# Optimization experiments

Hardware: AMD Instinct MI355X
Metric: run time of the kernel (lower is better)

Reference implementation:

```python
"""Two layers of a hybrid causal decoder trunk with parallel head groups (Hymba-style).

Each layer (sandwich RMSNorm around every sub-layer, post-norm output added to the residual):
  h = h + 1/2 * postnorm(SwiGLU_1(prenorm(h)))                      # macaron half-step FFN
  z = prenorm(h) @ W_in  -> columns split among three mixers:
        A: stick-breaking attention, 6 heads x 128 (strictly causal, no positions)
        B: S5 diagonal complex SSM, 512 channels = 32 groups x 16, 64-dim complex state per group, GELU+GLU
        C: differential attention, 6 heads (q/k 2x64, v 128) + shared T5 relative bias
  h = h + postnorm(concat(A, B, C) @ W_out)
  h = h + 1/2 * postnorm(SwiGLU_2(prenorm(h)))                      # macaron half-step FFN

Input x: (BATCH, SEQ, D_MODEL) float32. Output: (BATCH, SEQ, D_MODEL).
"""
import math
import jax, jax.numpy as jnp
from jax import lax

D_MODEL = 2048
BATCH = 4
SEQ = 2048
DEPTH = 2

HEAD_DIM = 128
SB_HEADS = 6
SB_WIDTH = SB_HEADS * HEAD_DIM
SSM_CH_PER_GROUP = 16
SSM_GROUPS = 32
SSM_WIDTH = SSM_GROUPS * SSM_CH_PER_GROUP
SSM_STATE = 64
DIFF_HEADS = 6
DIFF_QK_DIM = HEAD_DIM // 2
DIFF_QK_WIDTH = DIFF_HEADS * 2 * DIFF_QK_DIM
DIFF_WIDTH = DIFF_HEADS * HEAD_DIM
MIX_WIDTH = SB_WIDTH + SSM_WIDTH + DIFF_WIDTH
IN_SPLIT_SIZES = (SB_WIDTH, SB_WIDTH, SB_WIDTH, SSM_WIDTH, DIFF_QK_WIDTH, DIFF_QK_WIDTH, DIFF_WIDTH)
IN_COLS = 3 * SB_WIDTH + SSM_WIDTH + 2 * DIFF_QK_WIDTH + DIFF_WIDTH
D_FF = 5632
FFN_RESIDUAL_WEIGHT = 0.5
NUM_BUCKETS = 32
MAX_DISTANCE = 128
Q_BLOCK = 128
NORM_EPS = 1e-6
DT_MIN = 1e-3
DT_MAX = 1e-1


def rms_norm(x, g):
    xf = x.astype(jnp.float32)
    y = xf * lax.rsqrt(jnp.mean(xf * xf, axis=-1, keepdims=True) + NORM_EPS)
    return (y * g.astype(jnp.float32)).astype(x.dtype)


def swiglu(x, w_gate, w_up, w_down):
    return (jax.nn.silu(x @ w_gate) * (x @ w_up)) @ w_down


def split_heads(t, n_heads, d):
    b, s, _ = t.shape
    return t.reshape(b, s, n_heads, d).transpose(0, 2, 1, 3)


def to_blocks(t):
    b, h, s, d = t.shape
    return jnp.moveaxis(t.reshape(b, h, s // Q_BLOCK, Q_BLOCK, d), 2, 0)


def from_blocks(t):
    nb, b, h, q, d = t.shape
    return jnp.transpose(t, (1, 0, 3, 2, 4)).reshape(b, nb * q, h * d)


def t5_bucket(q_pos, k_pos):
    n = jnp.maximum(q_pos[:, None] - k_pos[None, :], 0)
    max_exact = NUM_BUCKETS // 2
    nf = jnp.maximum(n, 1).astype(jnp.float32)
    large = max_exact + (jnp.log(nf / max_exact) / math.log(MAX_DISTANCE / max_exact)
                         * (NUM_BUCKETS - max_exact)).astype(jnp.int32)
    large = jnp.minimum(large, NUM_BUCKETS - 1)
    return jnp.where(n < max_exact, n, large)


def stick_breaking_attention(q, k, v):
    s = q.shape[2]
    scale = 1.0 / math.sqrt(HEAD_DIM)
    k_pos = jnp.arange(s, dtype=jnp.int32)

    def block(args):
        qb, q0 = args
        z = jnp.einsum('bhqd,bhkd->bhqk', qb, k, preferred_element_type=jnp.float32) * scale
        q_pos = q0 + jnp.arange(Q_BLOCK, dtype=jnp.int32)
        mask = k_pos[None, :] < q_pos[:, None]
        log_beta = jax.nn.log_sigmoid(z)
        log_keep = jnp.where(mask, jax.nn.log_sigmoid(-z), 0.0)
        between = lax.cumsum(log_keep, axis=3, reverse=True) - log_keep
        weights = jnp.where(mask, jnp.exp(log_beta + between), 0.0)
        return jnp.einsum('bhqk,bhkd->bhqd', weights.astype(v.dtype), v)

    starts = jnp.arange(s // Q_BLOCK, dtype=jnp.int32) * Q_BLOCK
    return from_blocks(lax.map(block, (to_blocks(q), starts)))


def diff_attention(q1, q2, k1, k2, v, lam, rel_bias):
    s = q1.shape[2]
    scale = 1.0 / math.sqrt(DIFF_QK_DIM)
    k_pos = jnp.arange(s, dtype=jnp.int32)
    neg = jnp.finfo(jnp.float32).min

    def block(args):
        q1b, q2b, q0 = args
        q_pos = q0 + jnp.arange(Q_BLOCK, dtype=jnp.int32)
        bias = jnp.transpose(rel_bias[t5_bucket(q_pos, k_pos)], (2, 0, 1)).astype(jnp.float32)
        mask = k_pos[None, :] <= q_pos[:, None]

        def probs(qb, kk):
            logits = jnp.einsum('bhqd,bhkd->bhqk', qb, kk, preferred_element_type=jnp.float32) * scale + bias
            return jax.nn.softmax(jnp.where(mask, logits, neg), axis=-1)

        p = probs(q1b, k1) - lam * probs(q2b, k2)
        return jnp.einsum('bhqk,bhkd->bhqd', p.astype(v.dtype), v)

    starts = jnp.arange(s // Q_BLOCK, dtype=jnp.int32) * Q_BLOCK
    return from_blocks(lax.map(block, (to_blocks(q1), to_blocks(q2), starts)))


def s5_mixer(u, a_re, a_im, log_dt, b_re, b_im, c_re, c_im, d_skip, w_glu, b_glu):
    bsz, s, _ = u.shape
    f32 = jnp.float32
    uf = u.astype(f32).reshape(bsz, s, SSM_GROUPS, SSM_CH_PER_GROUP)
    ar, ai = a_re.astype(f32), a_im.astype(f32)
    dt = jnp.exp(log_dt.astype(f32))[:, None]
    mag = jnp.exp(ar * dt)
    lb_re, lb_im = mag * jnp.cos(ai * dt), mag * jnp.sin(ai * dt)
    den = ar * ar + ai * ai
    f_re = ((lb_re - 1.0) * ar + lb_im * ai) / den
    f_im = (lb_im * ar - (lb_re - 1.0) * ai) / den
    br, bi = b_re.astype(f32), b_im.astype(f32)
    bb_re = f_re[..., None] * br - f_im[..., None] * bi
    bb_im = f_re[..., None] * bi + f_im[..., None] * br
    bu_re = jnp.einsum('gpc,bsgc->bsgp', bb_re, uf)
    bu_im = jnp.einsum('gpc,bsgc->bsgp', bb_im, uf)
    el_re = jnp.broadcast_to(lb_re, (1, s, SSM_GROUPS, SSM_STATE))
    el_im = jnp.broadcast_to(lb_im, (1, s, SSM_GROUPS, SSM_STATE))

    def combine(e1, e2):
        a1r, a1i, b1r, b1i = e1
        a2r, a2i, b2r, b2i = e2
        return (a2r * a1r - a2i * a1i, a2r * a1i + a2i * a1r,
                a2r * b1r - a2i * b1i + b2r, a2r * b1i + a2i * b1r + b2i)

    _, _, x_re, x_im = lax.associative_scan(combine, (el_re, el_im, bu_re, bu_im), axis=1)
    y = (jnp.einsum('gcp,bsgp->bsgc', c_re.astype(f32), x_re)
         - jnp.einsum('gcp,bsgp->bsgc', c_im.astype(f32), x_im)
         + d_skip.astype(f32) * uf)
    y = jax.nn.gelu(y.reshape(bsz, s, SSM_WIDTH)).astype(u.dtype)
    return y * jax.nn.sigmoid(y @ w_glu + b_glu)


def setup_inputs(seed: int = 0) -> dict:
    key = jax.random.key(seed)
    keys = iter(jax.random.split(key, 48))

    def nrm(shape, scale):
        return jax.random.normal(next(keys), shape, jnp.float32) * scale

    def gain(shape):
        return 1.0 + nrm(shape, 0.02)

    L, D, F = DEPTH, D_MODEL, D_FF
    G, P, C = SSM_GROUPS, SSM_STATE, SSM_CH_PER_GROUP
    n_idx = jnp.arange(P, dtype=jnp.float32)
    inp = {}
    inp["x"] = nrm((BATCH, SEQ, D), 1.0)
    inp["ffn1_pre_g"] = gain((L, D))
    inp["ffn1_w_gate"] = nrm((L, D, F), D ** -0.5)
    inp["ffn1_w_up"] = nrm((L, D, F), D ** -0.5)
    inp["ffn1_w_down"] = nrm((L, F, D), F ** -0.5)
    inp["ffn1_post_g"] = gain((L, D))
    inp["mix_pre_g"] = gain((L, D))
    inp["w_in"] = nrm((L, D, IN_COLS), D ** -0.5)
    inp["ssm_a_re"] = -0.5 + nrm((L, G, P), 0.01)
    inp["ssm_a_im"] = math.pi * n_idx + nrm((L, G, P), 0.01)
    inp["ssm_log_dt"] = jax.random.uniform(next(keys), (L, G), jnp.float32,
                                           math.log(DT_MIN), math.log(DT_MAX))
    inp["ssm_b_re"] = nrm((L, G, P, C), (2 * C) ** -0.5)
    inp["ssm_b_im"] = nrm((L, G, P, C), (2 * C) ** -0.5)
    inp["ssm_c_re"] = nrm((L, G, C, P), (2 * P) ** -0.5)
    inp["ssm_c_im"] = nrm((L, G, C, P), (2 * P) ** -0.5)
    inp["ssm_d"] = nrm((L, G, C), 1.0)
    inp["ssm_w_glu"] = nrm((L, SSM_WIDTH, SSM_WIDTH), SSM_WIDTH ** -0.5)
    inp["ssm_b_glu"] = nrm((L, SSM_WIDTH), 0.02)
    inp["diff_lq1"] = nrm((L, DIFF_QK_DIM), 0.1)
    inp["diff_lk1"] = nrm((L, DIFF_QK_DIM), 0.1)
    inp["diff_lq2"] = nrm((L, DIFF_QK_DIM), 0.1)
    inp["diff_lk2"] = nrm((L, DIFF_QK_DIM), 0.1)
    inp["diff_subln_g"] = gain((L, HEAD_DIM))
    inp["rel_bias"] = nrm((NUM_BUCKETS, DIFF_HEADS), 0.5)
    inp["w_out"] = nrm((L, MIX_WIDTH, D), MIX_WIDTH ** -0.5)
    inp["mix_post_g"] = gain((L, D))
    inp["ffn2_pre_g"] = gain((L, D))
    inp["ffn2_w_gate"] = nrm((L, D, F), D ** -0.5)
    inp["ffn2_w_up"] = nrm((L, D, F), D ** -0.5)
    inp["ffn2_w_down"] = nrm((L, F, D), F ** -0.5)
    inp["ffn2_post_g"] = gain((L, D))
    return inp


def reference(x, ffn1_pre_g, ffn1_w_gate, ffn1_w_up, ffn1_w_down, ffn1_post_g,
              mix_pre_g, w_in, ssm_a_re, ssm_a_im, ssm_log_dt, ssm_b_re, ssm_b_im,
              ssm_c_re, ssm_c_im, ssm_d, ssm_w_glu, ssm_b_glu,
              diff_lq1, diff_lk1, diff_lq2, diff_lk2, diff_subln_g, rel_bias,
              w_out, mix_post_g,
              ffn2_pre_g, ffn2_w_gate, ffn2_w_up, ffn2_w_down, ffn2_post_g):
    split_points = [sum(IN_SPLIT_SIZES[:i + 1]) for i in range(len(IN_SPLIT_SIZES) - 1)]
    h = x
    for l in range(DEPTH):
        y = swiglu(rms_norm(h, ffn1_pre_g[l]), ffn1_w_gate[l], ffn1_w_up[l], ffn1_w_down[l])
        h = h + FFN_RESIDUAL_WEIGHT * rms_norm(y, ffn1_post_g[l])

        xn = rms_norm(h, mix_pre_g[l])
        proj = xn @ w_in[l]
        sb_q, sb_k, sb_v, ssm_u, dq, dk, dv = jnp.split(proj, split_points, axis=-1)
        b, s, _ = proj.shape

        o_sb = stick_breaking_attention(split_heads(sb_q, SB_HEADS, HEAD_DIM),
                                        split_heads(sb_k, SB_HEADS, HEAD_DIM),
                                        split_heads(sb_v, SB_HEADS, HEAD_DIM))

        o_ssm = s5_mixer(ssm_u, ssm_a_re[l], ssm_a_im[l], ssm_log_dt[l], ssm_b_re[l], ssm_b_im[l],
                         ssm_c_re[l], ssm_c_im[l], ssm_d[l], ssm_w_glu[l], ssm_b_glu[l])

        qh = dq.reshape(b, s, DIFF_HEADS, 2, DIFF_QK_DIM).transpose(3, 0, 2, 1, 4)
        kh = dk.reshape(b, s, DIFF_HEADS, 2, DIFF_QK_DIM).transpose(3, 0, 2, 1, 4)
        vh = split_heads(dv, DIFF_HEADS, HEAD_DIM)
        lambda_init = 0.8 - 0.6 * math.exp(-0.3 * l)
        lam = (jnp.exp(jnp.sum(diff_lq1[l].astype(jnp.float32) * diff_lk1[l].astype(jnp.float32)))
               - jnp.exp(jnp.sum(diff_lq2[l].astype(jnp.float32) * diff_lk2[l].astype(jnp.float32)))
               + lambda_init)
        o_diff = diff_attention(qh[0], qh[1], kh[0], kh[1], vh, lam, rel_bias)
        o_diff = rms_norm(o_diff.reshape(b, s, DIFF_HEADS, HEAD_DIM), diff_subln_g[l]) * (1.0 - lambda_init)
        o_diff = o_diff.reshape(b, s, DIFF_WIDTH)

        mixed = jnp.concatenate([o_sb, o_ssm, o_diff], axis=-1)
        h = h + rms_norm(mixed @ w_out[l], mix_post_g[l])

        y = swiglu(rms_norm(h, ffn2_pre_g[l]), ffn2_w_gate[l], ffn2_w_up[l], ffn2_w_down[l])
        h = h + FFN_RESIDUAL_WEIGHT * rms_norm(y, ffn2_post_g[l])
    return h
```

## Files before the change

### kernel.hip

```cpp
#include <hip/hip_runtime.h>
#include <cstdio>
#include <cstdint>
namespace pg8 {
#define PG8_LAS __attribute__((address_space(3)))
typedef unsigned short bf16_t;
typedef short bf16x8 __attribute__((ext_vector_type(8)));
typedef float f32x4 __attribute__((ext_vector_type(4)));
typedef unsigned u32x4 __attribute__((ext_vector_type(4)));
constexpr int BM = 256, BK = 64, HALF = 128, HTB = HALF * BK * 2  , STAGE_BYTES = 8 * HTB, NXCD = 8, WGM = 8;

__host__ __device__ __forceinline__ int lds_byte(int r, int c) { const int st = (r >> 4) * 2 + (c >> 5), rr = r & 15, cc = c & 31, ob = rr * 64 + cc * 2; return st * 1024 + (ob ^ (((ob >> 9) & 1) << 5)); }
__host__ __device__ __forceinline__ void stage_rc(int b, int& R, int& C) { const int st = b / 1024, sb = b % 1024, swz = sb ^ (((sb >> 9) & 1) << 5); R = (st >> 1) * 16 + swz / 64; C = (st & 1) * 32 + (swz % 64) / 2; }
__host__ __device__ __forceinline__ int perm32(int rho) { const int n = rho >> 4, i = rho & 15; return 8 * (i >> 2) + 4 * n + (i & 3); }

struct Unit { int pm, pn; };
struct Gemm { const bf16_t* A; const bf16_t* Bt; int M, N, K; };

struct StaticOrder {
    int nM, nN, nwg, G, c;
    __host__ __device__ void init(int M, int N, int G_, int c_) { nM = M / BM; nN = N / BM; nwg = nM * nN; G = G_; c = c_; }
    __host__ __device__ bool next(int i, Unit& u) const {
        const long L = (long)i * G + c; if (L >= nwg) return false;
        int wgid = (int)L; { const int q = nwg / NXCD, r = nwg % NXCD, xcd = wgid % NXCD, off = wgid / NXCD; wgid = (xcd < r ? xcd * (q + 1) : r * (q + 1) + (xcd - r) * q) + off; }
        const int nig = WGM * nN, gid = wgid / nig, fm = gid * WGM, gsz = (nM - fm) < WGM ? (nM - fm) : WGM;
// ... 575 lines not shown
#pragma unroll
      for (int s = 0; s < 4; ++s) *(LAS u32x4*)(qp + 32 * s) = *(const u32x4*)(Qg + 16 * s); }
    const bf16* Kg = PROJ + rowb * INC + C_DK + hd * 128; const bf16* Vg = PROJ + rowb * INC + C_DV + hd * 128;
    float m = -1e30f, l = 0.f;
    f32x16 o[4];
#pragma unroll
    for (int d = 0; d < 4; ++d)
#pragma unroll
        for (int i = 0; i < 16; ++i) o[d][i] = 0.f;
    const int nt = ((q0 + 127) >> 6) + 1;
    u32x4 krA[2], vrA[2], krB[2], vrB[2];
    tile_prefetch(krA, Kg, tid); tile_prefetch(vrA, Vg, tid);
    tile_prefetch(krB, Kg + (size_t)64 * INC, tid); tile_prefetch(vrB, Vg + (size_t)64 * INC, tid);
#define DIFF_TILE(kt_, KR, VR) do { \
        const int buf = (kt_) & 1; \
        LAS char* Kb = lds + A_K + buf * KBYTES; LAS char* Vb = lds + A_V + buf * VBYTES; \
        tile_store(Kb, KP, KR, tid); tile_store(Vb, VP, VR, tid); \
        __syncthreads(); \
        if ((kt_) + 2 < nt) { tile_prefetch(KR, Kg + (size_t)(((kt_) + 2) * 64) * INC, tid); tile_prefetch(VR, Vg + (size_t)(((kt_) + 2) * 64) * INC, tid); } \
        const int k0 = (kt_) * 64; \
        if (k0 <= qw + 31) { \
            const bool far = (qw - (k0 + 63)) >= 128; const float bfar = bt[128]; \
            const bool two = (k0 + 32 <= qw + 31); \
            const LAS char* kp = Kb + r * KP + 16 * h + 128 * mp; \
            bf16x8 Pa, Pb, Pc, Pd; \
            f32x16 c0 = diff_qk(kp, qp), c1; \
            if (two) c1 = diff_qk(kp + 32 * KP, qp); \
            diff_sm(c0, far, bfar, bt, q, k0 + 4 * h, m, l, o, Pa, Pb); \
            pv_half(o, Vb, 0, Pa, Pb, lane); \
            if (two) { diff_sm(c1, far, bfar, bt, q, k0 + 32 + 4 * h, m, l, o, Pc, Pd); pv_half(o, Vb, 1, Pc, Pd, lane); } \
            __builtin_amdgcn_sched_barrier(0); \
        } } while (0)
#pragma unroll 1
    for (int kt = 0; kt < nt; kt += 2) { DIFF_TILE(kt, krA, vrA); DIFF_TILE(kt + 1, krB, vrB); }
#undef DIFF_TILE
    l += __shfl_xor(l, 32);
    const float inv = (mp ? lam : 1.0f) / l;
    __syncthreads();
    LAS float* EX = (LAS float*)(lds + rg * 16384) + lane;
    if (mp == 1) {
#pragma unroll
        for (int d = 0; d < 4; ++d)
#pragma unroll
            for (int i = 0; i < 16; ++i) EX[(16 * d + i) * 64] = o[d][i] * inv; }
    __syncthreads();
    if (mp == 0) {
        float ss = 0.f;
#pragma unroll
        for (int db = 0; db < 4; ++db)
#pragma unroll
            for (int i = 0; i < 16; ++i) { const float v = o[db][i] * inv - EX[(16 * db + i) * 64]; o[db][i] = v; ss += v * v; }
        ss += __shfl_xor(ss, 32);
        const float rs = outscale / sqrtf(ss * (1.0f / 128.0f) + EPS);
        bf16* Og = MIX + (rowb + q) * DM + MIX_DIFF + hd * 128 + 4 * h;
#pragma unroll
        for (int db = 0; db < 4; ++db)
#pragma unroll
            for (int g = 0; g < 4; ++g) { const f32x4 gg = *(const f32x4*)(subg + 32 * db + 8 * g + 4 * h);
                u32x2 ov; ov.x = cvtpk(o[db][4 * g] * rs * gg.x, o[db][4 * g + 1] * rs * gg.y); ov.y = cvtpk(o[db][4 * g + 2] * rs * gg.z, o[db][4 * g + 3] * rs * gg.w); *(u32x2*)(Og + 32 * db + 8 * g) = ov; }
    }
    __syncthreads();
}

constexpr int S_E = 0, S_XT = 16384, S_XTB = 32 * KP;
__device__ __forceinline__ float gelu_tanh(float y) {
    const float a = 0.7978845608028654f * (y + 0.044715f * y * y * y);
    const float t = 1.0f - 2.0f / (__expf(2.0f * a) + 1.0f);
    return 0.5f * y * (1.0f + t);
}
#define SSM_BU(uf_) \
    f32x16 a_re, b_re, a_im, b_im; \
    { f32x16 z; _Pragma("unroll") for (int i = 0; i < 16; ++i) z[i] = 0.f; \
      a_re = MFMA32(uf_, bfrag[0], z); b_re = MFMA32(uf_, bfrag[1], z); a_im = MFMA32(uf_, bfrag[2], z); b_im = MFMA32(uf_, bfrag[3], z); \
      _Pragma("unroll") for (int i = 0; i < 16; ++i) { \
          auto s1 = __builtin_amdgcn_permlane32_swap(__float_as_uint(a_re[i]), __float_as_uint(b_re[i]), false, false); a_re[i] = __uint_as_float(s1[0]); b_re[i] = __uint_as_float(s1[1]); \
          auto s2 = __builtin_amdgcn_permlane32_swap(__float_as_uint(a_im[i]), __float_as_uint(b_im[i]), false, false); a_im[i] = __uint_as_float(s2[0]); b_im[i] = __uint_as_float(s2[1]); } }
#define SSM_ADV(bur_, bui_) do { const float nxr = lr * xr - li * xi + (bur_), nxi = lr * xi + li * xr + (bui_); xr = nxr; xi = nxi; } while (0)
__device__ __forceinline__ void ssm_unit(LAS char* lds, int l, const bf16* PROJ, bf16* YSB, int b, int g, unsigned* done_cnt) {
    int tid_o = threadIdx.x; asm volatile("" : "+v"(tid_o)); const int tid = tid_o, lane = tid & 63, r = lane & 31, h = lane >> 5, w = __builtin_amdgcn_readfirstlane(tid >> 6);
    const int lg = l * 32 + g;
    const size_t rowb = (size_t)b * SEQ;
    LAS float* E = (LAS float*)(lds + S_E);
    LAS char* XT = lds + S_XT + w * S_XTB;
    const int trow = 16 * ((r >> 2) & 1) + (r & 3) + 4 * (r >> 3);
    const float ar = IN(8)[lg * 64 + lane], ai = IN(9)[lg * 64 + lane], dt = expf(IN(10)[lg]);
    const float mag = expf(ar * dt); const float lr = mag * cosf(ai * dt), li = mag * sinf(ai * dt);
    const float den = ar * ar + ai * ai;
    const float fr = ((lr - 1.0f) * ar + li * ai) / den, fi = (li * ar - (lr - 1.0f) * ai) / den;
    bf16x8 bfrag[4];
    { float bbr[16], bbi[16], pbr[16], pbi[16];
      const f32x4* br4 = (const f32x4*)(IN(11) + ((size_t)lg * 64 + lane) * 16); const f32x4* bi4 = (const f32x4*)(IN(12) + ((size_t)lg * 64 + lane) * 16);
#pragma unroll
      for (int j = 0; j < 4; ++j) { const f32x4 br = br4[j], bi = bi4[j];
#pragma unroll
          for (int e = 0; e < 4; ++e) { bbr[4 * j + e] = fr * br[e] - fi * bi[e]; bbi[4 * j + e] = fr * bi[e] + fi * br[e]; } }
#pragma unroll
      for (int c = 0; c < 16; ++c) { pbr[c] = __shfl_xor(bbr[c], 32); pbi[c] = __shfl_xor(bbi[c], 32); }
#pragma unroll
      for (int nb = 0; nb < 4; ++nb) { const bool own = ((nb & 1) == h); float v[8];
#pragma unroll
          for (int j = 0; j < 8; ++j) { const float o_ = (nb < 2) ? (h ? bbr[8 + j] : bbr[j]) : (h ? bbi[8 + j] : bbi[j]); const float p_ = (nb < 2) ? (h ? pbr[8 + j] : pbr[j]) : (h ? pbi[8 + j] : pbi[j]); v[j] = own ? o_ : p_; }
          u32x4 pk; pk.x = cvtpk(v[0], v[1]); pk.y = cvtpk(v[2], v[3]); pk.z = cvtpk(v[4], v[5]); pk.w = cvtpk(v[6], v[7]); bfrag[nb] = __builtin_bit_cast(bf16x8, pk); } }
    bf16x8 cmf[9];
#pragma unroll
    for (int s = 0; s < 8; ++s) { u32x4 pk = {0u, 0u, 0u, 0u};
        if (r < 16) { const float* src = (s < 4 ? IN(13) : IN(14)) + ((size_t)lg * 16 + r) * 64 + 16 * (s & 3) + 8 * h; const float sg = s < 4 ? 1.0f : -1.0f;
            const f32x4 a = *(const f32x4*)src * sg, c = *(const f32x4*)(src + 4) * sg;
            pk.x = cvtpk(a.x, a.y); pk.y = cvtpk(a.z, a.w); pk.z = cvtpk(c.x, c.y); pk.w = cvtpk(c.z, c.w); }
        cmf[s] = __builtin_bit_cast(bf16x8, pk); }
    { const float dsk = IN(15)[lg * 16 + (r & 15)]; float v[8];
#pragma unroll
      for (int j = 0; j < 8; ++j) v[j] = (r < 16 && (8 * h + j) == r) ? dsk : 0.f;
      u32x4 pk; pk.x = cvtpk(v[0], v[1]); pk.y = cvtpk(v[2], v[3]); pk.z = cvtpk(v[4], v[5]); pk.w = cvtpk(v[6], v[7]); cmf[8] = __builtin_bit_cast(bf16x8, pk); }
    float l64r = lr, l64i = li;
#pragma unroll
    for (int s = 0; s < 6; ++s) { const float nr = l64r * l64r - l64i * l64i, ni = 2.0f * l64r * l64i; l64r = nr; l64i = ni; }
#define SSM_UADDR(bi_) (PROJ + (rowb + 64 * (w + 8 * ((bi_) >> 1)) + 32 * ((bi_) & 1) + trow) * INC + C_U + g * 16 + 8 * h)
    {
        bf16x8 ufc = *(const bf16x8*)SSM_UADDR(0);
        float xr = 0.f, xi = 0.f;
#pragma unroll 1
        for (int bi = 0; bi < 8; ++bi) {
            const bf16x8 ufn = *(const bf16x8*)SSM_UADDR(bi < 7 ? bi + 1 : 7);
            SSM_BU(ufc)
#pragma unroll
            for (int i = 0; i < 16; ++i) SSM_ADV(a_re[i], a_im[i]);
#pragma unroll
            for (int i = 0; i < 16; ++i) SSM_ADV(b_re[i], b_im[i]);
            if (bi & 1) { const int k = w + 8 * (bi >> 1); E[k * 128 + lane] = xr; E[k * 128 + 64 + lane] = xi; xr = 0.f; xi = 0.f; }
            ufc = ufn;
        }
    }
    __syncthreads();
    LAS char* xw = XT + 2 * lane;
    const LAS char* xrd = XT + r * KP + 16 * h;
    {
        float cr = 0.f, ci = 0.f;
#pragma unroll 1
        for (int k = 0; k < w; ++k) { const float er = E[k * 128 + lane], ei = E[k * 128 + 64 + lane]; const float nr = l64r * cr - l64i * ci + er, ni = l64r * ci + l64i * cr + ei; cr = nr; ci = ni; }
        bf16x8 ufc = *(const bf16x8*)SSM_UADDR(0);
        float xr = cr, xi = ci;
#pragma unroll 1
        for (int bi = 0; bi < 8; ++bi) {
            const bf16x8 ufn = *(const bf16x8*)SSM_UADDR(bi < 7 ? bi + 1 : 7);
            const size_t row0 = rowb + 64 * (w + 8 * (bi >> 1)) + 32 * (bi & 1);
            { SSM_BU(ufc)
#pragma unroll
              for (int i = 0; i < 16; ++i) { SSM_ADV(a_re[i], a_im[i]); const unsigned pk = cvtpk(xr, xi); const int rho = 8 * (i >> 2) + (i & 3);
                  *(LAS unsigned short*)(xw + rho * KP) = (unsigned short)pk; *(LAS unsigned short*)(xw + rho * KP + 128) = (unsigned short)(pk >> 16); }
#pragma unroll
              for (int i = 0; i < 16; ++i) { SSM_ADV(b_re[i], b_im[i]); const unsigned pk = cvtpk(xr, xi); const int rho = 8 * (i >> 2) + 4 + (i & 3);
                  *(LAS unsigned short*)(xw + rho * KP) = (unsigned short)pk; *(LAS unsigned short*)(xw + rho * KP + 128) = (unsigned short)(pk >> 16); } }
            WAVE_SYNC();
            f32x16 y;
#pragma unroll
            for (int i = 0; i < 16; ++i) y[i] = 0.f;
            y = MFMA32(cmf[8], ufc, y);
#pragma unroll
            for (int s = 0; s < 8; ++s) { const bf16x8 xa = *(const LAS bf16x8*)(xrd + 32 * s); y = MFMA32(cmf[s], xa, y); }
            {
                bf16* yo = YSB + (row0 + trow) * 512 + g * 16 + 4 * h;
                u32x2 w0, w1;
                w0.x = pk2(gelu_tanh(y[0]), gelu_tanh(y[1])); w0.y = pk2(gelu_tanh(y[2]), gelu_tanh(y[3]));
                w1.x = pk2(gelu_tanh(y[4]), gelu_tanh(y[5])); w1.y = pk2(gelu_tanh(y[6]), gelu_tanh(y[7]));
                *(u32x2*)yo = w0; *(u32x2*)(yo + 8) = w1;
            }
            WAVE_SYNC();
            if ((bi & 1) && bi < 7) {
                const int k0c = w + 8 * (bi >> 1);
#pragma unroll 1
                for (int k = k0c; k < k0c + 8; ++k) { const float er = E[k * 128 + lane], ei = E[k * 128 + 64 + lane]; const float nr = l64r * cr - l64i * ci + er, ni = l64r * ci + l64i * cr + ei; cr = nr; ci = ni; }
                xr = cr; xi = ci;
            }
            ufc = ufn;
        }
    }
    asm volatile("s_waitcnt vmcnt(0)" ::: "memory");
    __syncthreads();
    if (tid == 0) { __builtin_amdgcn_fence(__ATOMIC_RELEASE, "agent"); asm volatile("s_waitcnt vmcnt(0)" ::: "memory"); __hip_atomic_fetch_add(done_cnt, 1u, __ATOMIC_RELAXED, __HIP_MEMORY_SCOPE_AGENT); }
}
#undef SSM_UADDR
#undef SSM_BU
#undef SSM_ADV
constexpr int I_G = (DM / 64) * (FF / 32), I_D = (FF / 64) * (DM / 32), I_IN = (DM / 64) * (INC / 32), I_OUT = (DM / 64) * (DM / 32), I_GLU = (512 / 64) * (512 / 32);
constexpr int CV_PER_LAYER = 4 * I_G + 2 * I_D + I_IN + I_OUT + I_GLU, CV_TOTAL = NLAYER * CV_PER_LAYER;
static_assert(CV_TOTAL % 8 == 0 && (2 * I_G) % 8 == 0, "batches of 8");
__device__ __forceinline__ void convert_item(int it, unsigned char* wsb, LAS float* scr, int lane) {
    const int l = it / CV_PER_LAYER; int r = it % CV_PER_LAYER;
    unsigned char* lw0 = wsb + WS_W + (size_t)l * LW_SIZE;
    if (r < I_G) { transpose_item(IN(2) + (size_t)l * DM * FF, DM, FF, (bf16*)(lw0 + LW_GU1), 1, scr, r, lane); return; } r -= I_G;
    if (r < I_G) { transpose_item(IN(3) + (size_t)l * DM * FF, DM, FF, (bf16*)(lw0 + LW_GU1), 2, scr, r, lane); return; } r -= I_G;
    if (r < I_D) { transpose_item(IN(4) + (size_t)l * FF * DM, FF, DM, (bf16*)(lw0 + LW_D1), 0, scr, r, lane); return; } r -= I_D;
    if (r < I_IN) { transpose_item(IN(7) + (size_t)l * DM * INC, DM, INC, (bf16*)(lw0 + LW_IN), 0, scr, r, lane); return; } r -= I_IN;
    if (r < I_OUT) { transpose_item(IN(24) + (size_t)l * DM * DM, DM, DM, (bf16*)(lw0 + LW_OUT), 0, scr, r, lane); return; } r -= I_OUT;
    if (r < I_GLU) { transpose_item(IN(16) + (size_t)l * 512 * 512, 512, 512, (bf16*)(lw0 + LW_GLU), 0, scr, r, lane); return; } r -= I_GLU;
    if (r < I_G) { transpose_item(IN(27) + (size_t)l * DM * FF, DM, FF, (bf16*)(lw0 + LW_GU2), 1, scr, r, lane); return; } r -= I_G;
    if (r < I_G) { transpose_item(IN(28) + (size_t)l * DM * FF, DM, FF, (bf16*)(lw0 + LW_GU2), 2, scr, r, lane); return; } r -= I_G;
    transpose_item(IN(29) + (size_t)l * FF * DM, FF, DM, (bf16*)(lw0 + LW_D2), 0, scr, r, lane);
}
__device__ __forceinline__ void convert_static(int start, int end, int b0, int nb, unsigned char* wsb, LAS unsigned char* lds) {
    const int ib = (int)blockIdx.x - b0; if (ib < 0 || ib >= nb) return;
    int tid_o = threadIdx.x; asm volatile("" : "+v"(tid_o)); const int lane = tid_o & 63, wave = __builtin_amdgcn_readfirstlane(tid_o >> 6);
    LAS float* scr = (LAS float*)(lds + wave * 16384);
#pragma unroll 1
    for (int it = start + ib * NWAVES + wave; it < end; it += nb * NWAVES) convert_item(it, wsb, scr, lane);
}
__device__ __forceinline__ void convert_batch64(int c0, unsigned char* wsb, LAS unsigned char* lds) {
    int tid_o = threadIdx.x; asm volatile("" : "+v"(tid_o)); const int lane = tid_o & 63, wave = __builtin_amdgcn_readfirstlane(tid_o >> 6);
    LAS float* scr = (LAS float*)(lds + wave * 16384);
#pragma unroll 1
    for (int j = 0; j < 8; ++j) convert_item(c0 + 8 * wave + j, wsb, scr, lane);
}
#ifndef CV_UPFRONT
#define CV_UPFRONT 1
#endif
#if CV_UPFRONT
constexpr int CV_P0_END = CV_TOTAL, CV_A_END = CV_TOTAL, CV_B_END = CV_TOTAL, CV_M_END = CV_TOTAL, CV_MB = 0;
#else
constexpr int CV_P0_END = 2 * I_G;
constexpr int CV_A_END = 4 * I_G + I_D + I_IN + I_OUT + I_GLU - 2 * I_G + 2048;
constexpr int CV_B_END = CV_PER_LAYER;
constexpr int CV_M_END = CV_PER_LAYER + 2 * I_G + I_D + I_IN + I_OUT + I_GLU;
constexpr int CV_MB = (CV_M_END - CV_B_END) / 64;
#endif
static_assert((CV_M_END - CV_B_END) % 64 == 0, "mixer-phase conversion batches");
#ifndef PHASE_MASK
#define PHASE_MASK 0xFFFF
#endif
#define PH(k) if constexpr (((PHASE_MASK) >> (k)) & 1)
#ifndef MK_SYNC
#define MK_SYNC() do { XcdBarrier xb_; xb_.bar = (unsigned*)ws + 1024; xb_.x = xb_xcc_id(); xb_.st = (volatile LAS unsigned*)(lds + LDS_BYTES - 32); xcd_barrier(xb_); } while (0)
#endif
#ifndef CV_P0_LIM
#define CV_P0_LIM (2 * I_G)
#endif
#ifndef CV_LIM_GU1
#define CV_LIM_GU1 32000
#endif
#ifndef CV_LIM_WIN
#define CV_LIM_WIN 52000
#endif
#ifndef CV_LIM_MIX
#define CV_LIM_MIX 64000
#endif
__global__ void __launch_bounds__(NTHREADS, 2) fwd_megakernel(Args args) {
    extern __shared__ __attribute__((aligned(16))) unsigned char lds_raw[];
    cg::grid_group grid = cg::this_grid();
    LAS unsigned char* lds = (LAS unsigned char*)lds_raw;
    const int G = gridDim.x, bid = blockIdx.x, ngw = G * NWAVES;
    if (threadIdx.x < 2) ((volatile LAS unsigned*)(lds + LDS_BYTES - 32))[threadIdx.x] = 0u;
    __syncthreads();
    (void)xcd_barrier_post((unsigned*)(kargs_ptr()->ws) + 1024, (volatile LAS unsigned*)(lds + LDS_BYTES - 32));
#define LANE_SETUP() int tid_o = threadIdx.x; asm volatile("" : "+v"(tid_o)); const int lane = tid_o & 63, wave = __builtin_amdgcn_readfirstlane(tid_o >> 6), gw = bid * NWAVES + wave; (void)gw; (void)lane
#define ws (kargs_ptr()->ws)
#define XN ((bf16*)(ws + WS_XN))
#define BIG ((bf16*)(ws + WS_BIG))
#define Y ((bf16*)(ws + WS_Y))
#define MIX ((bf16*)(ws + WS_MIX))
#define YS ((float*)(ws + WS_YS))
#define YSB ((bf16*)(ws + WS_YSB))
#define H (kargs_ptr()->out)

    { convert_static(0, CV_P0_END, 0, G, ws, lds);
      PH(0) { LANE_SETUP();
        row_pass(nullptr, IN(0), nullptr, XN, nullptr, 0.f, IN(1), gw, ngw, lane); }
    }
    if (__builtin_expect(kargs_ptr()->out == nullptr, 0)) grid.sync();
    MK_SYNC();

#pragma unroll 1
    for (int l = 0; l < NLAYER; ++l) {
#define lw (ws + WS_W + (size_t)l * LW_SIZE)
#pragma unroll 1
        for (int f = 0; f < 2; ++f) {
            PH(1) { pg8::Gemm g{XN, (const bf16*)(lw + (f ? LW_GU2 : LW_GU1)), M, 2 * FF, DM}; pg8::StaticOrder S; S.init(M, 2 * FF, G, bid);
              pg8::EpiSwiGLU E{BIG, FF};
              pg8::gemm_phase<pg8::EpiSwiGLU, pg8::StaticOrder, true, true>(lds, g, S, E); }
            MK_SYNC();
            PH(2) { pg8::Gemm g{BIG, (const bf16*)(lw + (f ? LW_D2 : LW_D1)), M, DM, FF}; pg8::StaticOrder S; S.init(M, DM, G, bid);
              pg8::EpiBf16Plain E{Y, DM};
              pg8::gemm_phase<pg8::EpiBf16Plain, pg8::StaticOrder, true, true>(lds, g, S, E); }
            MK_SYNC();
            PH(3) { LANE_SETUP(); const float* gpost = (f ? IN(30) : IN(5)) + (size_t)l * DM;
              const float* gpre = f == 0 ? IN(6) + (size_t)l * DM : (l + 1 < NLAYER ? IN(1) + (size_t)(l + 1) * DM : nullptr);
              row_pass(Y, (l == 0 && f == 0) ? IN(0) : (const float*)H, H, XN, gpost, 0.5f, gpre, gw, ngw, lane); }
            if (f == 1) break;
            MK_SYNC();
            PH(4) { pg8::Gemm g{XN, (const bf16*)(lw + LW_IN), M, INC, DM}; pg8::StaticOrder S; S.init(M, INC, G, bid);
              pg8::EpiBf16Plain E{BIG, INC};
              pg8::gemm_phase<pg8::EpiBf16Plain, pg8::StaticOrder, true, true>(lds, g, S, E); }
            MK_SYNC();
#ifndef MIX_REPS
#define MIX_REPS 1
#endif
            {
                LANE_SETUP();
                const float lambda_init = 0.8f - 0.6f * expf(-0.3f * (float)l);
                const float d1 = wave_sum(IN(18)[l * 64 + lane] * IN(19)[l * 64 + lane]);
                const float d2 = wave_sum(IN(20)[l * 64 + lane] * IN(21)[l * 64 + lane]);
                const float lam = expf(d1) - expf(d2) + lambda_init;
                volatile LAS int* slot = (volatile LAS int*)(lds + LDS_BYTES - 64);
                const unsigned myx = xb_xcc_id() & 7u;
#pragma unroll 1
                for (unsigned xo = 0; xo < 8; ++xo) {
                    const int x = (int)((myx + xo) & 7u);
                    unsigned* ctr = (unsigned*)ws + 64 * (l * 8 + x);
                    for (;;) {
                        if (tid_o == 0) *slot = (int)atomicAdd(ctr, 1u);
                        __syncthreads();
                        const int item = *slot;
                        __syncthreads();
                        if (item >= 64) break;
                        if (item < 24 || item >= 40) { PH(5) { const int di = item < 24 ? item : item - 16; const int qb = 15 - (di / 3), bh = 8 * (di % 3) + x;
                            diff_unit((LAS char*)lds, BIG, MIX, IN(23), lam, 1.0f - lambda_init, IN(22) + (size_t)l * 128, bh / 6, bh % 6, qb); } }
                        else { PH(6) { const int u = 8 * (item - 24) + x; ssm_unit((LAS char*)lds, l, BIG, YSB, u / 32, u % 32, (unsigned*)ws + 6144 + 64 * (l * 4 + u / 32)); } }
                    }
                }
            }
            PH(7) { int tid_o = threadIdx.x; asm volatile("" : "+v"(tid_o));
                volatile LAS int* slot = (volatile LAS int*)(lds + LDS_BYTES - 64);
                const unsigned myx = xb_xcc_id() & 7u;
#pragma unroll 1
                for (unsigned xo = 0; xo < 8; ++xo) {
                    const int x = (int)((myx + xo) & 7u);
                    unsigned* ctr = (unsigned*)ws + 4608 + 64 * (l * 8 + x);
                    for (;;) {
                        if (tid_o == 0) *slot = (int)atomicAdd(ctr, 1u);
                        __syncthreads();
                        const int item = *slot;
                        __syncthreads();
                        if (item >= 24) break;
                        const int qb = 7 - (item / 3), bh = 8 * (item % 3) + x; sb_unit((LAS char*)lds, BIG, MIX, bh / 6, bh % 6, qb);
                    }
                }
            }
            PH(8) { int tid_o = threadIdx.x; asm volatile("" : "+v"(tid_o));
                volatile LAS int* slot = (volatile LAS int*)(lds + LDS_BYTES - 64);
                unsigned* ctr = (unsigned*)ws + 5632 + 64 * l;
                for (;;) {
                    if (tid_o == 0) *slot = (int)atomicAdd(ctr, 1u);
                    __syncthreads();
                    const int item = *slot;
                    __syncthreads();
                    if (item >= 64) break;
                    pg8::Gemm g{YSB, (const bf16*)(lw + LW_GLU), M, 512, 512};
                    pg8::GatedUnit S1{pg8::Unit{item >> 1, item & 1}, (unsigned*)ws + 6144 + 64 * (l * 4 + (item >> 4)), 32u};
                    pg8::EpiGlu E{MIX + MIX_SSM, DM, YSB, 512, IN(17) + (size_t)l * 512};
                    pg8::gemm_phase<pg8::EpiGlu, pg8::GatedUnit, true, true>(lds, g, S1, E);
                    __syncthreads();
                }
            }
            MK_SYNC();
            PH(9) { pg8::Gemm g{MIX, (const bf16*)(lw + LW_OUT), M, DM, DM}; pg8::StaticOrder S; S.init(M, DM, G, bid);
              pg8::EpiBf16Plain E{Y, DM};
              pg8::gemm_phase<pg8::EpiBf16Plain, pg8::StaticOrder, true, true>(lds, g, S, E); }
            MK_SYNC();
            PH(3) { LANE_SETUP(); row_pass(Y, H, H, XN, IN(25) + (size_t)l * DM, 1.0f, IN(26) + (size_t)l * DM, gw, ngw, lane); }
            MK_SYNC();
        }
        if (l + 1 < NLAYER) MK_SYNC();
    }
}

#undef ws
#undef XN
#undef BIG
#undef Y
#undef MIX
#undef YS
#undef YSB
#undef H
#undef lw
extern "C" void kernel_launch(void* const* d_in, const int* in_sizes, int n_in, void* d_out, int out_size, void* d_ws, size_t ws_size, hipStream_t stream) {
    static int grid = 0;
    if (grid == 0) {
        if (n_in != 31 || out_size != M * DM || ws_size < WS_END) { fprintf(stderr, "kernel_launch: unexpected shapes (n_in %d, out %d, ws %zu < %zu)\n", n_in, out_size, ws_size, (size_t)WS_END); grid = -1; return; }
        int dev = 0, cus = 0, per_cu = 0;
        hipGetDevice(&dev); hipDeviceGetAttribute(&cus, hipDeviceAttributeMultiprocessorCount, dev);
        if (hipFuncSetAttribute((const void*)fwd_megakernel, hipFuncAttributeMaxDynamicSharedMemorySize, LDS_BYTES) != hipSuccess) { fprintf(stderr, "kernel_launch: hipFuncSetAttribute failed\n"); grid = -1; return; }
        hipOccupancyMaxActiveBlocksPerMultiprocessor(&per_cu, (const void*)fwd_megakernel, NTHREADS, LDS_BYTES);
        if (per_cu < 1) { fprintf(stderr, "kernel_launch: occupancy query says %d blocks per CU\n", per_cu); per_cu = 1; }
        (void)hipGetLastError();
        grid = cus * 1;
    }
    if (grid < 0) return;
    if (hipMemsetAsync(d_ws, 0, 65536, stream) != hipSuccess) { fprintf(stderr, "kernel_launch: memset failed\n"); return; }
    Args a{};
    for (int i = 0; i < 31; ++i) a.in[i] = (const float*)d_in[i];
    a.out = (float*)d_out; a.ws = (unsigned char*)d_ws;
    void* kargs[] = {&a};
    hipError_t e = hipLaunchCooperativeKernel((const void*)fwd_megakernel, dim3(grid), dim3(NTHREADS), kargs, LDS_BYTES, stream);
    if (e != hipSuccess) fprintf(stderr, "kernel_launch: cooperative launch failed: %s (grid %d)\n", hipGetErrorString(e), grid);
}
```

Baseline: 3.094 ms.

## Interleave mixer work queues into staged schedule with deferred diff/SSM tail

Merges the diff/SSM, stick-breaking, and GLU work-queue loops into one four-stage loop. The first stage takes diff/SSM items only up to index 55. Then come the SB units, then the GLU tiles, and finally the last 9 diff/SSM items from a separate counter region. The aim is to let the SB and GLU work start earlier, so the long diff/SSM tail overlaps other work and load balance across workgroups improves. A new counter region (offset 12288) must be zeroed. The split also shifts the dependency ordering for GLU tiles, which wait on SSM completion counters, and that could cause stalls.

```diff
diff --git a/kernel.hip b/kernel.hip
--- a/kernel.hip
+++ b/kernel.hip
@@ -901,52 +901,33 @@
                 volatile LAS int* slot = (volatile LAS int*)(lds + LDS_BYTES - 64);
                 const unsigned myx = xb_xcc_id() & 7u;
 #pragma unroll 1
-                for (unsigned xo = 0; xo < 8; ++xo) {
-                    const int x = (int)((myx + xo) & 7u);
-                    unsigned* ctr = (unsigned*)ws + 64 * (l * 8 + x);
-                    for (;;) {
-                        if (tid_o == 0) *slot = (int)atomicAdd(ctr, 1u);
-                        __syncthreads();
-                        const int item = *slot;
-                        __syncthreads();
-                        if (item >= 64) break;
-                        if (item < 24 || item >= 40) { PH(5) { const int di = item < 24 ? item : item - 16; const int qb = 15 - (di / 3), bh = 8 * (di % 3) + x;
-                            diff_unit((LAS char*)lds, BIG, MIX, IN(23), lam, 1.0f - lambda_init, IN(22) + (size_t)l * 128, bh / 6, bh % 6, qb); } }
-                        else { PH(6) { const int u = 8 * (item - 24) + x; ssm_unit((LAS char*)lds, l, BIG, YSB, u / 32, u % 32, (unsigned*)ws + 6144 + 64 * (l * 4 + u / 32)); } }
+                for (int stage = 0; stage < 4; ++stage) {
+                    const unsigned nlists = (stage == 2) ? 1u : 8u;
+                    const int limit = stage == 0 ? 55 : (stage == 1 ? 24 : (stage == 2 ? 64 : 9));
+#pragma unroll 1
+                    for (unsigned xo = 0; xo < nlists; ++xo) {
+                        const int x = (int)((myx + xo) & 7u);
+                        unsigned* ctr = (unsigned*)ws + (stage == 0 ? 64 * (l * 8 + x) : (stage == 1 ? 4608 + 64 * (l * 8 + x) : (stage == 2 ? 5632 + 64 * l : 12288 + 64 * (l * 8 + x))));
+                        for (;;) {
+                            if (tid_o == 0) *slot = (int)atomicAdd(ctr, 1u);
+                            __syncthreads();
+                            int item = *slot;
+                            __syncthreads();
+                            if (item >= limit) break;
+                            if (stage == 0 || stage == 3) {
+                                if (stage == 3) item += 55;
+                                if (item < 24 || item >= 40) { PH(5) { const int di = item < 24 ? item : item - 16; const int qb = 15 - (di / 3), bh = 8 * (di % 3) + x;
+                                    diff_unit((LAS char*)lds, BIG, MIX, IN(23), lam, 1.0f - lambda_init, IN(22) + (size_t)l * 128, bh / 6, bh % 6, qb); } }
+                                else { PH(6) { const int u = 8 * (item - 24) + x; ssm_unit((LAS char*)lds, l, BIG, YSB, u / 32, u % 32, (unsigned*)ws + 6144 + 64 * (l * 4 + u / 32)); } }
+                            } else if (stage == 1) { PH(7) { const int qb = 7 - (item / 3), bh = 8 * (item % 3) + x; sb_unit((LAS char*)lds, BIG, MIX, bh / 6, bh % 6, qb); } }
+                            else { PH(8) {
+                                pg8::Gemm g{YSB, (const bf16*)(lw + LW_GLU), M, 512, 512};
+                                pg8::GatedUnit S1{pg8::Unit{item >> 1, item & 1}, (unsigned*)ws + 6144 + 64 * (l * 4 + (item >> 4)), 32u};
+                                pg8::EpiGlu E{MIX + MIX_SSM, DM, YSB, 512, IN(17) + (size_t)l * 512};
+                                pg8::gemm_phase<pg8::EpiGlu, pg8::GatedUnit, true, true>(lds, g, S1, E);
+                                __syncthreads(); } }
+                        }
                     }
-                }
-            }
-            PH(7) { int tid_o = threadIdx.x; asm volatile("" : "+v"(tid_o));
-                volatile LAS int* slot = (volatile LAS int*)(lds + LDS_BYTES - 64);
-                const unsigned myx = xb_xcc_id() & 7u;
-#pragma unroll 1
-                for (unsigned xo = 0; xo < 8; ++xo) {
-                    const int x = (int)((myx + xo) & 7u);
-                    unsigned* ctr = (unsigned*)ws + 4608 + 64 * (l * 8 + x);
-                    for (;;) {
-                        if (tid_o == 0) *slot = (int)atomicAdd(ctr, 1u);
-                        __syncthreads();
-                        const int item = *slot;
-                        __syncthreads();
-                        if (item >= 24) break;
-                        const int qb = 7 - (item / 3), bh = 8 * (item % 3) + x; sb_unit((LAS char*)lds, BIG, MIX, bh / 6, bh % 6, qb);
-                    }
-                }
-            }
-            PH(8) { int tid_o = threadIdx.x; asm volatile("" : "+v"(tid_o));
-                volatile LAS int* slot = (volatile LAS int*)(lds + LDS_BYTES - 64);
-                unsigned* ctr = (unsigned*)ws + 5632 + 64 * l;
-                for (;;) {
-                    if (tid_o == 0) *slot = (int)atomicAdd(ctr, 1u);
-                    __syncthreads();
-                    const int item = *slot;
-                    __syncthreads();
-                    if (item >= 64) break;
-                    pg8::Gemm g{YSB, (const bf16*)(lw + LW_GLU), M, 512, 512};
-                    pg8::GatedUnit S1{pg8::Unit{item >> 1, item & 1}, (unsigned*)ws + 6144 + 64 * (l * 4 + (item >> 4)), 32u};
-                    pg8::EpiGlu E{MIX + MIX_SSM, DM, YSB, 512, IN(17) + (size_t)l * 512};
-                    pg8::gemm_phase<pg8::EpiGlu, pg8::GatedUnit, true, true>(lds, g, S1, E);
-                    __syncthreads();
                 }
             }
             MK_SYNC();
```

Result: no change. 3.094 ms (-0.0%).
